# Kernel optimization log

Hardware: AMD Instinct MI355X
Metric: run time of the kernel (lower is better)

The kernel has to match this reference:

```python
import math
import jax, jax.numpy as jnp
from jax import lax

D_MODEL = 2048
BATCH = 4
SEQ = 2048
DEPTH = 2
DEC_BATCH = 128
DEC_SEQ = 8

MIX_WIDTH = D_MODEL
M_WIDTH = MIX_WIDTH // 2
M_HEADS = 4
M_DK = M_WIDTH // M_HEADS
M_DV = M_WIDTH // M_HEADS
S_WIDTH = MIX_WIDTH - M_WIDTH
S_HEADDIM = 64
S_HEADS = S_WIDTH // S_HEADDIM
S_GROUPS = 2
S_STATE = 128
S_CONV = 4
S_CONV_DIM = S_WIDTH + 2 * S_GROUPS * S_STATE
D_FF = ((8 * D_MODEL) // 3 + 127) // 128 * 128
FFN_CONV = 3
CHUNK = 64
ALPHA = (2 * DEPTH) ** 0.25
BETA = (8 * DEPTH) ** -0.25
LN_EPS = 1e-5
GN_EPS = 1e-6
SPLIT_SIZES = (M_WIDTH, M_WIDTH, M_WIDTH, M_WIDTH, M_HEADS, M_HEADS, S_WIDTH, S_CONV_DIM, S_HEADS)
IN_DIM = M_WIDTH * 4 + M_HEADS * 2 + S_WIDTH + S_CONV_DIM + S_HEADS


def split_columns(u, sizes):
    idx = []
    acc = 0
    for s in sizes[:-1]:
        acc += s
        idx.append(acc)
    return jnp.split(u, idx, axis=-1)


def layer_norm(x, g, b):
    xf = x.astype(jnp.float32)
    mu = jnp.mean(xf, axis=-1, keepdims=True)
    var = jnp.mean(jnp.square(xf - mu), axis=-1, keepdims=True)
    return ((xf - mu) * lax.rsqrt(var + LN_EPS) * g + b).astype(x.dtype)


def causal_dwconv(xp, w, bias):
    K = w.shape[0]
    T = xp.shape[1] - K + 1
    out = xp[:, 0:T] * w[0]
    for j in range(1, K):
        out = out + xp[:, j:j + T] * w[j]
    return out + bias


def chunk_len(T):
    return CHUNK if T % CHUNK == 0 else T


def to_chunks(a, L):
    B, T = a.shape[0], a.shape[1]
    return jnp.moveaxis(a.reshape((B, T // L, L) + a.shape[2:]), 1, 0)


def from_chunks(a):
    nc, B, L = a.shape[0], a.shape[1], a.shape[2]
    return jnp.moveaxis(a, 0, 1).reshape((B, nc * L) + a.shape[3:])


def mlstm_chunk(carry, inp):
    C, n, m = carry
    q, k, v, ig, lf = inp
    L = q.shape[1]
    causal = jnp.tril(jnp.ones((L, L), dtype=bool))[None, :, :, None]
    b = jnp.cumsum(lf, axis=1)
    log_w = jnp.where(causal, b[:, :, None, :] - b[:, None, :, :] + ig[:, None, :, :], -jnp.inf)
    log_inter = b + m[:, None, :]
    m_t = jnp.maximum(log_inter, jnp.max(log_w, axis=2))
    w_intra = jnp.exp(log_w - m_t[:, :, None, :])
    w_inter = jnp.exp(log_inter - m_t)
    s = jnp.einsum('bthd,bshd->btsh', q, k) * w_intra
    num = jnp.einsum('btsh,bshe->bthe', s, v) + w_inter[..., None] * jnp.einsum('bthd,bhde->bthe', q, C)
    den = jnp.sum(s, axis=2) + w_inter * jnp.einsum('bthd,bhd->bth', q, n)
    h = num / jnp.maximum(jnp.abs(den), jnp.exp(-m_t))[..., None]
    m_end = m_t[:, -1]
    w_end = jnp.exp(b[:, -1:, :] - b + ig - m_end[:, None, :])
    decay = jnp.exp(b[:, -1] + m - m_end)
    C_new = decay[..., None, None] * C + jnp.einsum('bsh,bshd,bshe->bhde', w_end, k, v)
    n_new = decay[..., None] * n + jnp.einsum('bsh,bshd->bhd', w_end, k)
    return (C_new, n_new, m_end), h


def mlstm_mixer(q, k, v, o_pre, i_pre, f_pre, b_i, b_f, norm_w, C0, n0, m0):
    f32 = jnp.float32
    B, T = q.shape[0], q.shape[1]
    q = q.reshape(B, T, M_HEADS, M_DK).astype(f32)
    k = k.reshape(B, T, M_HEADS, M_DK).astype(f32) * (M_DK ** -0.5)
    v = v.reshape(B, T, M_HEADS, M_DV).astype(f32)
    ig = (i_pre + b_i).astype(f32)
    lf = jax.nn.log_sigmoid((f_pre + b_f).astype(f32))
    L = chunk_len(T)
    xs = (to_chunks(q, L), to_chunks(k, L), to_chunks(v, L), to_chunks(ig, L), to_chunks(lf, L))
    (C, n, m), h = lax.scan(mlstm_chunk, (C0.astype(f32), n0.astype(f32), m0.astype(f32)), xs)
    h = from_chunks(h)
    mu = jnp.mean(h, axis=-1, keepdims=True)
    var = jnp.mean(jnp.square(h - mu), axis=-1, keepdims=True)
    hn = ((h - mu) * lax.rsqrt(var + GN_EPS)).reshape(B, T, M_WIDTH) * norm_w.astype(f32)
    out = hn * jax.nn.sigmoid(o_pre.astype(f32))
    return out, C, n, m


def ssd_chunk(S, inp):
    xs, dt, a, Bm, Cm = inp
    L = xs.shape[1]
    causal = jnp.tril(jnp.ones((L, L), dtype=bool))[None, :, :, None, None]
    b = jnp.cumsum(a, axis=1)
    decay = jnp.exp(jnp.where(causal, b[:, :, None] - b[:, None], -jnp.inf))
    cb = jnp.einsum('btgn,bsgn->btsg', Cm, Bm)
    mw = cb[..., None] * decay * dt[:, None]
    y = jnp.einsum('btsgh,bsghp->btghp', mw, xs) + jnp.exp(b)[..., None] * jnp.einsum('btgn,bghpn->btghp', Cm, S)
    w_end = jnp.exp(b[:, -1:] - b) * dt
    S_new = jnp.exp(b[:, -1])[..., None, None] * S + jnp.einsum('bsgh,bsgn,bsghp->bghpn', w_end, Bm, xs)
    return S_new, y


def ssd_mixer(z, xbc, dt_pre, conv_w, conv_b, dt_bias, A_log, D_skip, norm_w, S0, conv0):
    f32 = jnp.float32
    B, T = z.shape[0], z.shape[1]
    HG = S_HEADS // S_GROUPS
    xp = jnp.concatenate([conv0.astype(xbc.dtype), xbc], axis=1)
    conv_new = xp[:, -(S_CONV - 1):]
    xbc = jax.nn.silu(causal_dwconv(xp, conv_w, conv_b)).astype(f32)
    xs, Bm, Cm = jnp.split(xbc, [S_WIDTH, S_WIDTH + S_GROUPS * S_STATE], axis=-1)
    xs = xs.reshape(B, T, S_GROUPS, HG, S_HEADDIM)
    Bm = Bm.reshape(B, T, S_GROUPS, S_STATE)
    Cm = Cm.reshape(B, T, S_GROUPS, S_STATE)
    dt = jax.nn.softplus(dt_pre.astype(f32) + dt_bias.astype(f32)).reshape(B, T, S_GROUPS, HG)
    A = -jnp.exp(A_log.astype(f32)).reshape(S_GROUPS, HG)
    a = dt * A
    L = chunk_len(T)
    S0 = S0.astype(f32).reshape(B, S_GROUPS, HG, S_HEADDIM, S_STATE)
    inp = (to_chunks(xs, L), to_chunks(dt, L), to_chunks(a, L), to_chunks(Bm, L), to_chunks(Cm, L))
    S, y = lax.scan(ssd_chunk, S0, inp)
    y = from_chunks(y) + D_skip.astype(f32).reshape(S_GROUPS, HG)[..., None] * xs
    g = (y.reshape(B, T, S_WIDTH) * jax.nn.silu(z.astype(f32))).reshape(B, T, S_GROUPS, S_WIDTH // S_GROUPS)
    g = g * lax.rsqrt(jnp.mean(jnp.square(g), axis=-1, keepdims=True) + GN_EPS)
    out = g.reshape(B, T, S_WIDTH) * norm_w.astype(f32)
    return out, S.reshape(B, S_HEADS, S_HEADDIM, S_STATE), conv_new


def conv_ffn(x, w_up, conv_w, conv_b, w_down, buf):
    up = x @ w_up
    xp = jnp.concatenate([buf.astype(up.dtype), up], axis=1)
    buf_new = xp[:, -(FFN_CONV - 1):]
    c = causal_dwconv(xp, conv_w, conv_b)
    g, val = jnp.split(c, 2, axis=-1)
    return (jax.nn.silu(g) * val) @ w_down, buf_new


def layer(x, st, p):
    C0, n0, m0, S0, sconv0, fconv0 = st
    (w_in, b_i, b_f, m_norm_w, s_conv_w, s_conv_b, dt_bias, A_log, D_skip, s_norm_w, w_out,
     ln1_g, ln1_b, w_up, f_conv_w, f_conv_b, w_down, ln2_g, ln2_b) = p
    u = x @ w_in
    q, k, v, o_pre, i_pre, f_pre, z, xbc, dt_pre = split_columns(u, SPLIT_SIZES)
    h_m, C, n, m = mlstm_mixer(q, k, v, o_pre, i_pre, f_pre, b_i, b_f, m_norm_w, C0, n0, m0)
    h_s, S, sconv = ssd_mixer(z, xbc, dt_pre, s_conv_w, s_conv_b, dt_bias, A_log, D_skip, s_norm_w, S0, sconv0)
    mix = jnp.concatenate([h_m, h_s], axis=-1).astype(x.dtype) @ w_out
    x = layer_norm(ALPHA * x + mix, ln1_g, ln1_b)
    f, fconv = conv_ffn(x, w_up, f_conv_w, f_conv_b, w_down, fconv0)
    x = layer_norm(ALPHA * x + f, ln2_g, ln2_b)
    return x, (C, n, m, S, sconv, fconv)


def trunk(x, states, params):
    new = [[] for _ in states]
    for l in range(DEPTH):
        st_l = tuple(s[l] for s in states)
        p_l = tuple(w[l] for w in params)
        x, ns = layer(x, st_l, p_l)
        for j in range(len(ns)):
            new[j].append(ns[j])
    return x, tuple(jnp.stack(a, axis=0) for a in new)


def setup_inputs(seed: int = 0) -> dict:
    key = jax.random.key(seed)
    ks = iter(jax.random.split(key, 40))
    f32 = jnp.float32

    def nrm(shape, scale):
        return scale * jax.random.normal(next(ks), shape, f32)

    x_prompt = nrm((BATCH, SEQ, D_MODEL), 1.0)
    x_sample = nrm((DEC_BATCH, DEC_SEQ, D_MODEL), 1.0)
    state_mlstm_C = nrm((DEPTH, DEC_BATCH, M_HEADS, M_DK, M_DV), 0.5)
    state_mlstm_n = nrm((DEPTH, DEC_BATCH, M_HEADS, M_DK), 0.5)
    state_mlstm_m = nrm((DEPTH, DEC_BATCH, M_HEADS), 1.0)
    state_ssm = nrm((DEPTH, DEC_BATCH, S_HEADS, S_HEADDIM, S_STATE), 0.5)
    state_ssm_conv = nrm((DEPTH, DEC_BATCH, S_CONV - 1, S_CONV_DIM), 1.0)
    state_ffn_conv = nrm((DEPTH, DEC_BATCH, FFN_CONV - 1, 2 * D_FF), 1.0)
    w_in = nrm((DEPTH, D_MODEL, IN_DIM), D_MODEL ** -0.5)
    mlstm_b_i = nrm((DEPTH, M_HEADS), 0.1)
    mlstm_b_f = jnp.linspace(3.0, 6.0, M_HEADS, dtype=f32)[None, :] + nrm((DEPTH, M_HEADS), 0.1)
    mlstm_norm_w = 1.0 + nrm((DEPTH, M_WIDTH), 0.02)
    ssm_conv_w = nrm((DEPTH, S_CONV, S_CONV_DIM), S_CONV ** -0.5)
    ssm_conv_b = nrm((DEPTH, S_CONV_DIM), 0.02)
    dt0 = jnp.exp(jax.random.uniform(next(ks), (DEPTH, S_HEADS), f32, math.log(1e-3), math.log(1e-1)))
    ssm_dt_bias = dt0 + jnp.log(-jnp.expm1(-dt0))
    ssm_A_log = jnp.log(jax.random.uniform(next(ks), (DEPTH, S_HEADS), f32, 1.0, 16.0))
    ssm_D = 1.0 + nrm((DEPTH, S_HEADS), 0.1)
    ssm_norm_w = 1.0 + nrm((DEPTH, S_WIDTH), 0.02)
    w_out = nrm((DEPTH, MIX_WIDTH, D_MODEL), BETA * MIX_WIDTH ** -0.5)
    ln1_g = 1.0 + nrm((DEPTH, D_MODEL), 0.02)
    ln1_b = nrm((DEPTH, D_MODEL), 0.02)
    ffn_w_up = nrm((DEPTH, D_MODEL, 2 * D_FF), D_MODEL ** -0.5)
    ffn_conv_w = nrm((DEPTH, FFN_CONV, 2 * D_FF), FFN_CONV ** -0.5)
    ffn_conv_b = nrm((DEPTH, 2 * D_FF), 0.02)
    ffn_w_down = nrm((DEPTH, D_FF, D_MODEL), BETA * D_FF ** -0.5)
    ln2_g = 1.0 + nrm((DEPTH, D_MODEL), 0.02)
    ln2_b = nrm((DEPTH, D_MODEL), 0.02)
    return {'x_prompt': x_prompt, 'x_sample': x_sample,
            'state_mlstm_C': state_mlstm_C, 'state_mlstm_n': state_mlstm_n, 'state_mlstm_m': state_mlstm_m,
            'state_ssm': state_ssm, 'state_ssm_conv': state_ssm_conv, 'state_ffn_conv': state_ffn_conv,
            'w_in': w_in, 'mlstm_b_i': mlstm_b_i, 'mlstm_b_f': mlstm_b_f, 'mlstm_norm_w': mlstm_norm_w,
            'ssm_conv_w': ssm_conv_w, 'ssm_conv_b': ssm_conv_b, 'ssm_dt_bias': ssm_dt_bias,
# ... rest of the reference not shown
```

## Files before the change

### kernel.hip

```cpp
#include <hip/hip_runtime.h>
#include <hip/hip_cooperative_groups.h>
#include <cstdio>
namespace cg = cooperative_groups;

#ifndef MK_MULTI
#define MK_MULTI 0
#endif
#ifndef PROBE_REP
#define PROBE_REP -99
#endif
#ifndef PROBE_SYNCS
#define PROBE_SYNCS 0
#endif

#define DEV __device__ __forceinline__
#define LAS __attribute__((address_space(3)))
typedef unsigned short bf16_t;
typedef short bf16x8 __attribute__((ext_vector_type(8)));
typedef float f32x4 __attribute__((ext_vector_type(4)));
typedef float f32x2 __attribute__((ext_vector_type(2)));
typedef unsigned u32x4 __attribute__((ext_vector_type(4)));
typedef unsigned u32x2 __attribute__((ext_vector_type(2)));

constexpr int D = 2048, NPR = 8192, NSM = 1024, NTOK = 9216, INP = 6912, IN_DIM = 6680, DFF = 5504, DFF2 = 11008;
constexpr int UQ = 0, UK = 1024, UV = 2048, UO = 3072, UZ = 4096, UXS = 5120, UIG = 6656, UFG = 6660, UDT = 6664;
constexpr int NTHR = 512;
constexpr int LDS_BYTES = 136 * 1024;
constexpr float ALPHA = 1.41421356237309515f;

constexpr size_t O_YP = 0;
constexpr size_t O_YS = O_YP + (size_t)4 * 2048 * 2048;
constexpr size_t O_PC = O_YS + (size_t)128 * 8 * 2048;
constexpr size_t O_PN = O_PC + (size_t)2 * 4 * 4 * 256 * 256;
constexpr size_t O_PM = O_PN + (size_t)2 * 4 * 4 * 256;
constexpr size_t O_PS = O_PM + (size_t)2 * 4 * 4;
constexpr size_t O_PSC = O_PS + (size_t)2 * 4 * 16 * 64 * 128;
constexpr size_t O_PFC = O_PSC + (size_t)2 * 4 * 3 * 1536;
constexpr size_t O_SC = O_PFC + (size_t)2 * 4 * 2 * DFF2;
constexpr size_t O_SN = O_SC + (size_t)2 * 128 * 4 * 256 * 256;
constexpr size_t O_SM = O_SN + (size_t)2 * 128 * 4 * 256;
constexpr size_t O_SS = O_SM + (size_t)2 * 128 * 4;
constexpr size_t O_SSC = O_SS + (size_t)2 * 128 * 16 * 64 * 128;
constexpr size_t O_SFC = O_SSC + (size_t)2 * 128 * 3 * 1536;

constexpr size_t WS_WIN = 0;
constexpr size_t WS_WOUT = WS_WIN + (size_t)2 * INP * D * 2;
constexpr size_t WS_WUP = WS_WOUT + (size_t)2 * D * D * 2;
constexpr size_t WS_WDN = WS_WUP + (size_t)2 * DFF2 * D * 2;
constexpr size_t WS_XB = WS_WDN + (size_t)2 * D * DFF * 2;
constexpr size_t WS_XF = WS_XB + (size_t)NTOK * D * 2;
constexpr size_t WS_U = WS_XF + (size_t)NTOK * D * 4;
constexpr size_t WS_MIXIN = WS_U + (size_t)NTOK * INP * 2;
constexpr size_t WS_MIXF = WS_MIXIN + (size_t)NTOK * D * 2;
constexpr size_t WS_UP = WS_MIXF + (size_t)NTOK * D * 4;
constexpr size_t WS_ACT = WS_UP + (size_t)NTOK * DFF2 * 2;
constexpr size_t WS_PART = WS_ACT + (size_t)NTOK * DFF * 2;
constexpr size_t WS_SMALL = WS_PART + (size_t)8 * NSM * D * 4;
constexpr size_t WS_DBUF = WS_UP;
constexpr size_t WS_SBUF = WS_UP + (size_t)512 * 65536 * 4;
constexpr size_t WS_CT = WS_ACT;
constexpr size_t WS_ST = WS_ACT + (size_t)512 * 65536 * 2;
static_assert(WS_SBUF + (size_t)2048 * 8192 * 4 <= WS_ACT, "alias");
static_assert(WS_ST + (size_t)2048 * 8192 * 2 <= WS_PART, "alias");
constexpr size_t WS_NLOC = WS_SMALL;
constexpr size_t WS_NST = WS_NLOC + (size_t)512 * 256 * 4;
constexpr size_t WS_GSTAT = WS_NST + (size_t)512 * 256 * 4;
constexpr size_t WS_MST = WS_GSTAT + 4096;
constexpr size_t WS_SBSUM = WS_MST + 4096;
constexpr size_t WS_BAR = WS_SBSUM + 8192;
constexpr size_t WS_END = WS_BAR + 16384;

struct P {
    const float* x_prompt; const float* x_sample; const float* st_C; const float* st_n; const float* st_m; const float* st_ssm; const float* st_sconv; const float* st_fconv;
    const float* w_in; const float* b_i; const float* b_f; const float* m_norm_w; const float* s_conv_w; const float* s_conv_b; const float* dt_bias; const float* A_log; const float* D_skip;
    const float* s_norm_w; const float* w_out; const float* ln1_g; const float* ln1_b; const float* w_up; const float* f_conv_w; const float* f_conv_b; const float* w_down; const float* ln2_g; const float* ln2_b;
    float* out; unsigned char* ws; int ph_lo, ph_hi;
};

DEV float bf2f(bf16_t v) { return __uint_as_float(((unsigned)v) << 16); }
DEV bf16_t f2bf(float f) { unsigned u = __float_as_uint(f); u += 0x7FFFu + ((u >> 16) & 1u); return (bf16_t)(u >> 16); }
DEV unsigned pk2(float lo, float hi) { return (unsigned)f2bf(lo) | ((unsigned)f2bf(hi) << 16); }
DEV float bflo(unsigned w) { return __uint_as_float(w << 16); }
DEV float bfhi(unsigned w) { return __uint_as_float(w & 0xffff0000u); }
// ... 172 lines not shown
            PG8_STAGE(PG8_SB(1, 1), b3 + hstep, voffB);
            PG8_WAIT_V(6); PG8_BAR; PG8_MMA(1, 1, At, B1); PG8_BAR;
        }
        E(acc, cur, wr, wc, fr, fq);
        if (!has_next) break;
#pragma unroll
        for (int a = 0; a < 2; ++a)
#pragma unroll
            for (int b = 0; b < 2; ++b)
#pragma unroll
                for (int m = 0; m < 4; ++m)
#pragma unroll
                    for (int n = 0; n < 2; ++n) acc[a][b][m][n] = (f32x4){0.f, 0.f, 0.f, 0.f};
        cur = nxt; cA = nA; cB = nB; ++ui;
    }
    PG8_WAIT_V(0);
    if (wr == 0) PG8_BAR;
    PG8_BAR;
#undef PG8_SA
#undef PG8_SB
#undef PG8_STAGE
#undef PG8_LDA
#undef PG8_LDB
#undef PG8_MMA
#undef PG8_WAIT_V
#undef PG8_WAIT_L
#undef PG8_BAR
#undef PG8_SCHED
}
}

DEV int win_srccol(int n) { return n < 4096 ? n : (n < 6656 ? n + 8 : (n < 6664 ? n - 2560 : (n < 6680 ? n : -1))); }
DEV void transpose_tile(const float* __restrict__ src, int srcN, bf16_t* __restrict__ dst, int K, int n0, int k0, int mode, float* tile) {
    const int tid = threadIdx.x;
#pragma unroll
    for (int i = 0; i < 2; ++i) {
        const int kk = (tid >> 4) + 32 * i, nn4 = (tid & 15) * 4, n = n0 + nn4;
        const int sc = mode ? win_srccol(n) : n;
        f32x4 v = (f32x4){0.f, 0.f, 0.f, 0.f};
        if (sc >= 0) v = *(const f32x4*)(src + (size_t)(k0 + kk) * srcN + sc);
        if (mode && n >= 1024 && n < 2048) v = v * 0.0625f;
        tile[kk * 65 + nn4 + 0] = v[0]; tile[kk * 65 + nn4 + 1] = v[1]; tile[kk * 65 + nn4 + 2] = v[2]; tile[kk * 65 + nn4 + 3] = v[3];
    }
    __syncthreads();
    {
        const int nn = tid >> 3, kk8 = (tid & 7) * 8;
        u32x4 w;
        w.x = pk2(tile[(kk8 + 0) * 65 + nn], tile[(kk8 + 1) * 65 + nn]); w.y = pk2(tile[(kk8 + 2) * 65 + nn], tile[(kk8 + 3) * 65 + nn]);
        w.z = pk2(tile[(kk8 + 4) * 65 + nn], tile[(kk8 + 5) * 65 + nn]); w.w = pk2(tile[(kk8 + 6) * 65 + nn], tile[(kk8 + 7) * 65 + nn]);
        *(u32x4*)(dst + (size_t)(n0 + nn) * K + k0 + kk8) = w;
    }
    __syncthreads();
}
DEV void phase_prologue(const P& p, unsigned char* lds) {
    float* tile = (float*)lds;
    constexpr int T_WIN = (INP / 64) * (D / 64), T_WOUT = (D / 64) * (D / 64), T_WUP = (DFF2 / 64) * (D / 64), T_WDN = (D / 64) * (DFF / 64);
    constexpr int T_L = T_WIN + T_WOUT + T_WUP + T_WDN, T_X = NTOK * D / 4096;
    const int total = 2 * T_L + T_X;
    for (int u = blockIdx.x; u < total; u += gridDim.x) {
        if (u < 2 * T_L) {
            const int l = u / T_L; int r = u % T_L;
            if (r < T_WIN) { const int nt = r / (D / 64), kt = r % (D / 64);
                transpose_tile(p.w_in + (size_t)l * D * IN_DIM, IN_DIM, (bf16_t*)(p.ws + WS_WIN) + (size_t)l * INP * D, D, nt * 64, kt * 64, 1, tile); }
            else if ((r -= T_WIN) < T_WOUT) { const int nt = r / (D / 64), kt = r % (D / 64);
                transpose_tile(p.w_out + (size_t)l * D * D, D, (bf16_t*)(p.ws + WS_WOUT) + (size_t)l * D * D, D, nt * 64, kt * 64, 0, tile); }
            else if ((r -= T_WOUT) < T_WUP) { const int nt = r / (D / 64), kt = r % (D / 64);
                transpose_tile(p.w_up + (size_t)l * D * DFF2, DFF2, (bf16_t*)(p.ws + WS_WUP) + (size_t)l * DFF2 * D, D, nt * 64, kt * 64, 0, tile); }
            else { r -= T_WUP; const int nt = r / (DFF / 64), kt = r % (DFF / 64);
                transpose_tile(p.w_down + (size_t)l * DFF * D, D, (bf16_t*)(p.ws + WS_WDN) + (size_t)l * D * DFF, DFF, nt * 64, kt * 64, 0, tile); }
        } else {
            const size_t e = (size_t)(u - 2 * T_L) * 4096 + threadIdx.x * 8;
            const float* s = e < (size_t)NPR * D ? p.x_prompt + e : p.x_sample + (e - (size_t)NPR * D);
            const f32x4 a = *(const f32x4*)s, b = *(const f32x4*)(s + 4);
            u32x4 w; w.x = pk2(a[0], a[1]); w.y = pk2(a[2], a[3]); w.z = pk2(b[0], b[1]); w.w = pk2(b[2], b[3]);
            *(u32x4*)((bf16_t*)(p.ws + WS_XB) + e) = w;
        }
    }
}

DEV void mlstm_local(const P& p, int l, int unit, unsigned char* lds) {
    const int bh = unit >> 5, c = unit & 31, b = bh >> 2, h = bh & 3;
    int tid_ = threadIdx.x; asm volatile("" : "+v"(tid_)); const int tid = tid_, lane = tid & 63, w = tid >> 6, fr = lane & 15, fq = lane >> 4;
    const bf16_t* U = (const bf16_t*)(p.ws + WS_U) + (size_t)(b * 2048 + c * 64) * INP;
    float* wsh = (float*)lds;
    bf16_t* KW = (bf16_t*)(lds + 1024);
    bf16_t* V = KW + 64 * 272;
    float* gstat = (float*)(p.ws + WS_GSTAT);
    if (w == 0) {
        const float ig = bf2f(U[(size_t)lane * INP + UIG + h]) + p.b_i[l * 4 + h];
        const float lf = logsigf_(bf2f(U[(size_t)lane * INP + UFG + h]) + p.b_f[l * 4 + h]);
        const float bs = wave_incl_sum(lf, lane);
        const float a = ig - bs;
        const float amax = wave_max(a);
        const float bsum = __shfl(bs, 63);
        wsh[lane] = expf(a - amax);
        if (lane == 0) { gstat[(bh * 32 + c) * 2] = bsum; gstat[(bh * 32 + c) * 2 + 1] = bsum + amax; }
    }
    __syncthreads();
#pragma unroll
    for (int i = 0; i < 4; ++i) {
        const int it = tid + 512 * i, s_ = it >> 5, d8 = (it & 31) * 8;
        const uint4 kv = *(const uint4*)(U + (size_t)s_ * INP + UK + h * 256 + d8);
// ... 56 lines not shown
#pragma unroll 1
    for (int cb = 0; cb < 32; cb += 8) {
        uint4 xx[8];
#pragma unroll
        for (int j = 0; j < 8; ++j) xx[j] = *(const uint4*)(Dp + (size_t)(cb + j) * 65536);
#pragma unroll
        for (int j = 0; j < 8; ++j) {
            const int c = cb + j;
            const float a = fA[c], bq = fB[c];
            float xf[8]; unpack8(xx[j], xf);
#pragma unroll
            for (int i = 0; i < 8; ++i) run[i] = a * run[i] + bq * xf[i];
            u32x4 wv; wv.x = pk2(run[0], run[1]); wv.y = pk2(run[2], run[3]); wv.z = pk2(run[4], run[5]); wv.w = pk2(run[6], run[7]);
            *(u32x4*)(Cp + (size_t)c * 65536) = wv;
        }
    }
    {
        float* o = p.out + O_PC + (size_t)(l * 16 + bh) * 65536;
        const int e = (int)(e0 >> 8), d0 = (int)(e0 & 255);
#pragma unroll
        for (int i = 0; i < 8; ++i) o[(d0 + i) * 256 + e] = run[i];
    }
    if (slab == 0 && tid < 256) {
        float r = 0.f;
        const float* nl = (const float*)(p.ws + WS_NLOC) + (size_t)bh * 32 * 256 + tid;
        float* ns = (float*)(p.ws + WS_NST) + (size_t)bh * 32 * 256 + tid;
        for (int c = 0; c < 32; ++c) { r = fA[c] * r + fB[c] * nl[c * 256]; ns[c * 256] = r; }
        p.out[O_PN + (size_t)(l * 16 + bh) * 256 + tid] = r;
    }
    __syncthreads();
}

DEV void ssd_scan(const P& p, int l, int unit, unsigned char* lds) {
    int tid_ = threadIdx.x; asm volatile("" : "+v"(tid_)); const int bhd = unit >> 1, slab = unit & 1, tid = tid_;
    float* dec = (float*)lds;
    if (tid < 32) dec[tid] = expf(((const float*)(p.ws + WS_SBSUM))[bhd * 32 + tid]);
    __syncthreads();
    const size_t e0 = (size_t)slab * 4096 + tid * 8;
    float run[8];
#pragma unroll
    for (int i = 0; i < 8; ++i) run[i] = 0.f;
    const float* Sp = (const float*)(p.ws + WS_SBUF) + (size_t)bhd * 32 * 8192 + e0;
    bf16_t* Tp = (bf16_t*)(p.ws + WS_ST) + (size_t)bhd * 32 * 8192 + e0;
#pragma unroll 1
    for (int cb = 0; cb < 32; cb += 8) {
        f32x4 xx[8][2];
#pragma unroll
        for (int j = 0; j < 8; ++j) { xx[j][0] = __builtin_nontemporal_load((const f32x4*)(Sp + (size_t)(cb + j) * 8192)); xx[j][1] = __builtin_nontemporal_load((const f32x4*)(Sp + (size_t)(cb + j) * 8192 + 4)); }
#pragma unroll
        for (int j = 0; j < 8; ++j) {
            const int c = cb + j;
            const float a = dec[c];
#pragma unroll
            for (int i = 0; i < 4; ++i) { run[i] = a * run[i] + xx[j][0][i]; run[4 + i] = a * run[4 + i] + xx[j][1][i]; }
            u32x4 wv; wv.x = pk2(run[0], run[1]); wv.y = pk2(run[2], run[3]); wv.z = pk2(run[4], run[5]); wv.w = pk2(run[6], run[7]);
            *(u32x4*)(Tp + (size_t)c * 8192) = wv;
        }
    }
    float* o = p.out + O_PS + (size_t)(l * 64 + bhd) * 8192 + e0;
    *(f32x4*)o = (f32x4){run[0], run[1], run[2], run[3]}; *(f32x4*)(o + 4) = (f32x4){run[4], run[5], run[6], run[7]};
    __syncthreads();
}

DEV void convstate_copy(const P& p, int l, int unit) {
    const bf16_t* Ub = (const bf16_t*)(p.ws + WS_U);
    int tid_ = threadIdx.x; asm volatile("" : "+v"(tid_));
    for (int i = tid_; i < 3 * 1536; i += NTHR) {
        const int j = i / 1536, ch = i % 1536;
        if (unit < 4) p.out[O_PSC + ((size_t)(l * 4 + unit) * 3 + j) * 1536 + ch] = bf2f(Ub[(size_t)(unit * 2048 + 2045 + j) * INP + UXS + ch]);
        else { const int b = unit - 4; p.out[O_SSC + ((size_t)(l * 128 + b) * 3 + j) * 1536 + ch] = bf2f(Ub[(size_t)(NPR + b * 8 + 5 + j) * INP + UXS + ch]); }
    }
}

DEV void mlstm_out(const P& p, int l, int unit, unsigned char* lds) {
    const int bh = unit >> 5, c = unit & 31, b = bh >> 2, h = bh & 3;
    int tid_ = threadIdx.x; asm volatile("" : "+v"(tid_)); const int tid = tid_, lane = tid & 63, w = tid >> 6, fr = lane & 15, fq = lane >> 4;
    const int r0 = b * 2048 + c * 64;
    const bf16_t* U = (const bf16_t*)(p.ws + WS_U) + (size_t)r0 * INP;
    bf16_t* Qs = (bf16_t*)lds;
    bf16_t* Ks = Qs + 64 * 264;
    bf16_t* V = Ks + 64 * 264;
    bf16_t* Ss = V + 64 * 272;
    float* fl = (float*)(lds + 113664);
    float* bsh = fl; float* ash = fl + 64; float* mth = fl + 128; float* wint = fl + 192; float* rdn = fl + 256; float* qn = fl + 320; float* nprev = fl + 384; float* red = fl + 640;
    float* stat = fl + 1152;
    if (w == 0) {
        const float ig = bf2f(U[(size_t)lane * INP + UIG + h]) + p.b_i[l * 4 + h];
        const float lf = logsigf_(bf2f(U[(size_t)lane * INP + UFG + h]) + p.b_f[l * 4 + h]);
        const float bs = wave_incl_sum(lf, lane);
        const float a = ig - bs;
        const float cm = wave_incl_max(a, lane);
        const float mprev = c > 0 ? ((const float*)(p.ws + WS_MST))[bh * 32 + c - 1] : 0.f;
        const float mt = bs + fmaxf(mprev, cm);
// ... 130 lines not shown
    for (int j = 0; j < 4; ++j) {
        const int back = 3 - j;
        if (tpos - back >= 0) {
            const uint4 x = *(const uint4*)(Urow - (size_t)back * INP + UXS + ch8);
            float xf[8]; unpack8(x, xf);
            const f32x4 w0 = *(const f32x4*)(cw + j * 1536 + ch8), w1 = *(const f32x4*)(cw + j * 1536 + ch8 + 4);
            o[0] += w0[0] * xf[0]; o[1] += w0[1] * xf[1]; o[2] += w0[2] * xf[2]; o[3] += w0[3] * xf[3];
            o[4] += w1[0] * xf[4]; o[5] += w1[1] * xf[5]; o[6] += w1[2] * xf[6]; o[7] += w1[3] * xf[7];
        }
    }
#pragma unroll
    for (int i = 0; i < 8; ++i) o[i] = siluf_(o[i]);
}

DEV void ssd_local(const P& p, int l, int unit, unsigned char* lds) {
    const int b = unit >> 6, g = (unit >> 5) & 1, c = unit & 31;
    int tid_ = threadIdx.x; asm volatile("" : "+v"(tid_)); const int tid = tid_, lane = tid & 63, w = tid >> 6, fr = lane & 15, fq = lane >> 4;
    const int r0 = b * 2048 + c * 64;
    const bf16_t* U = (const bf16_t*)(p.ws + WS_U) + (size_t)r0 * INP;
    bf16_t* XW = (bf16_t*)lds;
    bf16_t* Bmn = XW + 64 * 528;
    float* wsh = (float*)(lds + 86016);
    {
        const int head = g * 8 + w;
        const float dt = softplusf_(bf2f(U[(size_t)lane * INP + UDT + head]) + p.dt_bias[l * 16 + head]);
        const float a = -expf(p.A_log[l * 16 + head]) * dt;
        const float bs = wave_incl_sum(a, lane);
        const float bL = __shfl(bs, 63);
        wsh[w * 64 + lane] = expf(bL - bs) * dt;
        if (lane == 0) ((float*)(p.ws + WS_SBSUM))[(b * 16 + head) * 32 + c] = bL;
    }
    __syncthreads();
    const float* cw = p.s_conv_w + (size_t)l * 4 * 1536; const float* cb = p.s_conv_b + (size_t)l * 1536;
    for (int i = 0; i < 10; ++i) {
        const int it = tid + 512 * i, t = it / 80, gidx = it % 80;
        const int ch8 = gidx < 64 ? g * 512 + gidx * 8 : 1024 + g * 128 + (gidx - 64) * 8;
        float v[8];
        ssd_conv8(U + (size_t)t * INP, c * 64 + t, cw, cb, ch8, v);
        if (gidx < 64) { const float sc = wsh[(gidx >> 3) * 64 + t];
            u32x4 wv; wv.x = pk2(v[0] * sc, v[1] * sc); wv.y = pk2(v[2] * sc, v[3] * sc); wv.z = pk2(v[4] * sc, v[5] * sc); wv.w = pk2(v[6] * sc, v[7] * sc);
            *(u32x4*)(XW + t * 528 + gidx * 8) = wv; }
        else { u32x4 wv; wv.x = pk2(v[0], v[1]); wv.y = pk2(v[2], v[3]); wv.z = pk2(v[4], v[5]); wv.w = pk2(v[6], v[7]);
            *(u32x4*)(Bmn + t * 144 + (gidx - 64) * 8) = wv; }
    }
    __syncthreads();
    f32x4 acc[4][8];
#pragma unroll
    for (int m = 0; m < 4; ++m)
#pragma unroll
        for (int n = 0; n < 8; ++n) acc[m][n] = (f32x4){0.f, 0.f, 0.f, 0.f};
#pragma unroll
    for (int ks = 0; ks < 2; ++ks) {
        bf16x8 xf[4];
#pragma unroll
        for (int m = 0; m < 4; ++m) xf[m] = tr_frag(XW, 528, 32 * ks, 64 * w + 16 * m, lane);
#pragma unroll
        for (int n = 0; n < 8; ++n) { const bf16x8 bf_ = tr_frag(Bmn, 144, 32 * ks, 16 * n, lane);
#pragma unroll
            for (int m = 0; m < 4; ++m) acc[m][n] = mfma16(bf_, xf[m], acc[m][n]); }
    }
    float* Sp = (float*)(p.ws + WS_SBUF) + (size_t)((b * 16 + g * 8 + w) * 32 + c) * 8192;
#pragma unroll
    for (int m = 0; m < 4; ++m)
#pragma unroll
        for (int n = 0; n < 8; ++n) *(f32x4*)(Sp + (16 * m + fr) * 128 + 16 * n + fq * 4) = acc[m][n];
    __syncthreads();
}

DEV void ssd_out(const P& p, int l, int unit, unsigned char* lds) {
    const int b = unit >> 6, g = (unit >> 5) & 1, c = unit & 31;
    int tid_ = threadIdx.x; asm volatile("" : "+v"(tid_)); const int tid = tid_, lane = tid & 63, w = tid >> 6, fr = lane & 15, fq = lane >> 4;
    const int r0 = b * 2048 + c * 64;
    const bf16_t* U = (const bf16_t*)(p.ws + WS_U) + (size_t)r0 * INP;
    bf16_t* Xs = (bf16_t*)lds;
    bf16_t* Bm = Xs + 64 * 528;
    bf16_t* Cm = Bm + 64 * 136;
    float* CB = (float*)(lds + 102400);
    float* bsh = (float*)(lds + 119808);
    float* dtsh = bsh + 512;
    float* red = dtsh + 512;
    float* stat = red + 512;
    const int head = g * 8 + w;
    {
        const float dt = softplusf_(bf2f(U[(size_t)lane * INP + UDT + head]) + p.dt_bias[l * 16 + head]);
        const float a = -expf(p.A_log[l * 16 + head]) * dt;
        const float bs = wave_incl_sum(a, lane);
        bsh[w * 64 + lane] = bs; dtsh[w * 64 + lane] = dt;
    }
    const float* cw = p.s_conv_w + (size_t)l * 4 * 1536; const float* cb = p.s_conv_b + (size_t)l * 1536;
    for (int i = 0; i < 12; ++i) {
        const int it = tid + 512 * i, t = it / 96, gidx = it % 96;
        const int ch8 = gidx < 64 ? g * 512 + gidx * 8 : (gidx < 80 ? 1024 + g * 128 + (gidx - 64) * 8 : 1280 + g * 128 + (gidx - 80) * 8);
        float v[8];
        ssd_conv8(U + (size_t)t * INP, c * 64 + t, cw, cb, ch8, v);
        u32x4 wv; wv.x = pk2(v[0], v[1]); wv.y = pk2(v[2], v[3]); wv.z = pk2(v[4], v[5]); wv.w = pk2(v[6], v[7]);
        if (gidx < 64) *(u32x4*)(Xs + t * 528 + gidx * 8) = wv;
        else if (gidx < 80) *(u32x4*)(Bm + t * 136 + (gidx - 64) * 8) = wv;
        else *(u32x4*)(Cm + t * 136 + (gidx - 80) * 8) = wv;
    }
    __syncthreads();
    {
        const int mt_ = w >> 1, nt0 = (w & 1) * 2;
        f32x4 cacc[2] = {(f32x4){0.f, 0.f, 0.f, 0.f}, (f32x4){0.f, 0.f, 0.f, 0.f}};
#pragma unroll
        for (int k0 = 0; k0 < 128; k0 += 32) {
            const bf16x8 a = *(const bf16x8*)(Cm + (16 * mt_ + fr) * 136 + k0 + fq * 8);
#pragma unroll
            for (int n = 0; n < 2; ++n) { const bf16x8 bb = *(const bf16x8*)(Bm + (16 * (nt0 + n) + fr) * 136 + k0 + fq * 8); cacc[n] = mfma16(a, bb, cacc[n]); }
        }
#pragma unroll
        for (int n = 0; n < 2; ++n)
#pragma unroll
            for (int j = 0; j < 4; ++j) CB[(16 * mt_ + fq * 4 + j) * 68 + 16 * (nt0 + n) + fr] = cacc[n][j];
    }
    __syncthreads();
    f32x4 acc1[4][4], acc2[4][4];
#pragma unroll
    for (int m = 0; m < 4; ++m)
#pragma unroll
        for (int n = 0; n < 4; ++n) { acc1[m][n] = (f32x4){0.f, 0.f, 0.f, 0.f}; acc2[m][n] = (f32x4){0.f, 0.f, 0.f, 0.f}; }
#pragma unroll
    for (int ks = 0; ks < 2; ++ks) {
        bf16x8 xf[4];
#pragma unroll
        for (int n = 0; n < 4; ++n) xf[n] = tr_frag(Xs, 528, 32 * ks, 64 * w + 16 * n, lane);
#pragma unroll
        for (int m = 0; m < 4; ++m) {
            if (ks * 32 > 16 * m + 15) continue;
// ... 453 lines not shown
            xb_add(&bar[XB_XGEN(b.x)], 1u);
            asm volatile("s_waitcnt vmcnt(0)" ::: "memory");
        } else {
            XB_SPIN(xb_ld(&bar[XB_XGEN(b.x)]) == gen, bar);
            __builtin_amdgcn_fence(__ATOMIC_ACQUIRE, "agent");
            asm volatile("s_waitcnt vmcnt(0)" ::: "memory");
        }
    }
    __syncthreads();
}

constexpr int NPHASE = 21;
DEV void run_phase(const P& p, int l, int q, unsigned char* lds) {
    int bid = blockIdx.x, G = gridDim.x; asm volatile("" : "+s"(bid), "+s"(G));
    if (q == 0) {
        pg8::Gemm g{(const bf16_t*)(p.ws + WS_XB), (const bf16_t*)(p.ws + WS_WIN) + (size_t)l * INP * D, NTOK, INP, D};
        pg8::StaticOrder S; S.init(NTOK, INP, D, G, bid);
        pg8::EpiBf16 E{(bf16_t*)(p.ws + WS_U), INP, nullptr};
        pg8::gemm_phase<pg8::EpiBf16, pg8::StaticOrder>((LAS unsigned char*)lds, g, S, E);
    } else if (q == 1) {
        const int par = bid & 1;
#pragma unroll 1
        for (int half = 0; half < 2; ++half) {
            if ((half ^ par) == 0) {
                for (int u = bid; u < 512; u += G) smp_mlstm(p, l, u, lds);
                for (int u = bid; u < 256; u += G) smp_ssd(p, l, u, lds);
            } else {
                for (int u = bid; u < 512; u += G) mlstm_local(p, l, u, lds);
                for (int u = bid; u < 256; u += G) ssd_local(p, l, u, lds);
            }
        }
    } else if (q == 2) {
        for (int u = bid; u < 256; u += G) mlstm_scan(p, l, u, lds);
        for (int u = bid; u < 128; u += G) ssd_scan(p, l, u, lds);
        for (int u = bid; u < 132; u += G) convstate_copy(p, l, u);
    } else if (q == 3) {
        for (int u = bid; u < 512; u += G) mlstm_out(p, l, u, lds);
        for (int u = bid; u < 256; u += G) ssd_out(p, l, u, lds);
    } else if (q == 4) {
        pg8::Gemm g{(const bf16_t*)(p.ws + WS_MIXIN), (const bf16_t*)(p.ws + WS_WOUT) + (size_t)l * D * D, NTOK, D, D};
        pg8::EpiBf16 E{(bf16_t*)(p.ws + WS_MIXF), D, (float*)(p.ws + WS_PART)};
        if (G == 256) { pg8::TailSplitOrder S; S.init(D, bid); pg8::gemm_phase<pg8::EpiBf16, pg8::TailSplitOrder>((LAS unsigned char*)lds, g, S, E); }
        else { pg8::StaticOrder S; S.init(NTOK, D, D, G, bid); pg8::gemm_phase<pg8::EpiBf16, pg8::StaticOrder>((LAS unsigned char*)lds, g, S, E); }
    } else if (q == 5) {
        phase_ln(p, l, 0);
    } else if (q == 6) {
        pg8::Gemm g{(const bf16_t*)(p.ws + WS_XB), (const bf16_t*)(p.ws + WS_WUP) + (size_t)l * DFF2 * D, NTOK, DFF2, D};
        pg8::StaticOrder S; S.init(NTOK, DFF2, D, G, bid);
        pg8::EpiBf16 E{(bf16_t*)(p.ws + WS_UP), DFF2, nullptr};
        pg8::gemm_phase<pg8::EpiBf16, pg8::StaticOrder>((LAS unsigned char*)lds, g, S, E);
    } else if (q == 7) {
        phase_ffn_gate(p, l);
    } else if (q == 8) {
        pg8::Gemm g{(const bf16_t*)(p.ws + WS_ACT), (const bf16_t*)(p.ws + WS_WDN) + (size_t)l * D * DFF, NTOK, D, DFF};
        pg8::EpiBf16 E{(bf16_t*)(p.ws + WS_MIXF), D, (float*)(p.ws + WS_PART)};
        if (G == 256) { pg8::TailSplitOrder S; S.init(DFF, bid); pg8::gemm_phase<pg8::EpiBf16, pg8::TailSplitOrder>((LAS unsigned char*)lds, g, S, E); }
        else { pg8::StaticOrder S; S.init(NTOK, D, DFF, G, bid); pg8::gemm_phase<pg8::EpiBf16, pg8::StaticOrder>((LAS unsigned char*)lds, g, S, E); }
    } else {
        phase_ln(p, l, 1);
    }
}
#if MK_MULTI
template <int T> __global__ void __launch_bounds__(NTHR, 2) k_unit(P p) {
    extern __shared__ __attribute__((aligned(16))) unsigned char lds[];
    const int l = p.ph_lo; int bid = blockIdx.x, G = gridDim.x;
    if (T == 11) for (int u = bid; u < 512; u += G) smp_mlstm(p, l, u, lds);
    if (T == 12) for (int u = bid; u < 256; u += G) smp_ssd(p, l, u, lds);
    if (T == 13) for (int u = bid; u < 512; u += G) mlstm_local(p, l, u, lds);
    if (T == 14) for (int u = bid; u < 256; u += G) ssd_local(p, l, u, lds);
    if (T == 31) for (int u = bid; u < 512; u += G) mlstm_out(p, l, u, lds);
    if (T == 32) for (int u = bid; u < 256; u += G) ssd_out(p, l, u, lds);
    if (T == 21) for (int u = bid; u < 256; u += G) mlstm_scan(p, l, u, lds);
    if (T == 22) for (int u = bid; u < 128; u += G) ssd_scan(p, l, u, lds);
}
template <int Q> __global__ void __launch_bounds__(NTHR, 2) k_phase(P p) {
    extern __shared__ __attribute__((aligned(16))) unsigned char lds[];
    if (Q < 0) phase_prologue(p, lds); else run_phase(p, p.ph_lo, Q, lds);
}
#else
__global__ void __launch_bounds__(NTHR, 2) mk_fwd(P p) {
    extern __shared__ __attribute__((aligned(16))) unsigned char lds[];
    cg::grid_group grid = cg::this_grid();
    if (p.ph_hi < 0) grid.sync();
    if (threadIdx.x < 4) ((unsigned*)(lds + LDS_BYTES - 16))[threadIdx.x] = 0u;
    __syncthreads();
    (void)xcd_barrier_post((unsigned*)(p.ws + WS_BAR), (volatile LAS unsigned*)(lds + LDS_BYTES - 16));
#define GSYNC() do { XcdBarrier b_; b_.bar = (unsigned*)(p.ws + WS_BAR); b_.x = xb_xcc_id(); b_.st = (volatile LAS unsigned*)(lds + LDS_BYTES - 16); xcd_barrier(b_); } while (0)
    phase_prologue(p, lds);
#pragma unroll 1
    for (int l = 0; l < 2; ++l) {
        GSYNC(); run_phase(p, l, 0, lds);
        GSYNC(); run_phase(p, l, 1, lds);
        GSYNC(); run_phase(p, l, 2, lds);
        GSYNC(); run_phase(p, l, 3, lds);
        GSYNC(); run_phase(p, l, 4, lds);
        GSYNC(); run_phase(p, l, 5, lds);
        GSYNC(); run_phase(p, l, 6, lds);
        GSYNC(); run_phase(p, l, 7, lds);
        GSYNC(); run_phase(p, l, 8, lds);
        GSYNC(); run_phase(p, l, 9, lds);
    }
    for (int i = 0; i < PROBE_SYNCS; ++i) GSYNC();
}
#endif

extern "C" void kernel_launch(void* const* d_in, const int* in_sizes, int n_in, void* d_out, int out_size, void* d_ws, size_t ws_size, hipStream_t stream) {
// ... 53 lines not shown
```

Measured before the change: 3.093 ms.

## Cache conv outputs, widen prologue transpose tiles, split SSD scan finer

The weight-transpose prologue now handles 128x64 tiles, issuing four nontemporal f32x4 loads per thread before writing LDS, which halves the tile count and gives more loads in flight. The SSD local phase writes the convolved x/B/C rows as bf16 into a workspace buffer that aliases the XF region, so the SSD output phase reads them back instead of redoing the depthwise convolution. The SSD state scan is split into four slabs per head instead of two, giving 256 work units for more parallelism. The risks are that the XF alias must not be live during these phases, the larger transpose tile needs more LDS, and the new buffer adds extra global writes.

```diff
diff --git a/kernel.hip b/kernel.hip
--- a/kernel.hip
+++ b/kernel.hip
@@ -49,6 +49,7 @@
 constexpr size_t WS_WDN = WS_WUP + (size_t)2 * DFF2 * D * 2;
 constexpr size_t WS_XB = WS_WDN + (size_t)2 * D * DFF * 2;
 constexpr size_t WS_XF = WS_XB + (size_t)NTOK * D * 2;
+constexpr size_t WS_XBC = WS_XF;
 constexpr size_t WS_U = WS_XF + (size_t)NTOK * D * 4;
 constexpr size_t WS_MIXIN = WS_U + (size_t)NTOK * INP * 2;
 constexpr size_t WS_MIXF = WS_MIXIN + (size_t)NTOK * D * 2;
@@ -287,42 +288,48 @@
 
 DEV int win_srccol(int n) { return n < 4096 ? n : (n < 6656 ? n + 8 : (n < 6664 ? n - 2560 : (n < 6680 ? n : -1))); }
 DEV void transpose_tile(const float* __restrict__ src, int srcN, bf16_t* __restrict__ dst, int K, int n0, int k0, int mode, float* tile) {
-    const int tid = threadIdx.x;
+    int tid_ = threadIdx.x; asm volatile("" : "+v"(tid_)); const int tid = tid_;
+    f32x4 v[4];
+#pragma unroll
+    for (int i = 0; i < 4; ++i) {
+        const int kk = (tid >> 5) + 16 * i, nn4 = (tid & 31) * 4, n = n0 + nn4;
+        const int sc = mode ? win_srccol(n) : n;
+        v[i] = (f32x4){0.f, 0.f, 0.f, 0.f};
+        if (sc >= 0) v[i] = __builtin_nontemporal_load((const f32x4*)(src + (size_t)(k0 + kk) * srcN + sc));
+        if (mode && n >= 1024 && n < 2048) v[i] = v[i] * 0.0625f;
+    }
+#pragma unroll
+    for (int i = 0; i < 4; ++i) {
+        const int kk = (tid >> 5) + 16 * i, nn4 = (tid & 31) * 4;
+        tile[kk * 129 + nn4 + 0] = v[i][0]; tile[kk * 129 + nn4 + 1] = v[i][1]; tile[kk * 129 + nn4 + 2] = v[i][2]; tile[kk * 129 + nn4 + 3] = v[i][3];
+    }
+    __syncthreads();
 #pragma unroll
     for (int i = 0; i < 2; ++i) {
-        const int kk = (tid >> 4) + 32 * i, nn4 = (tid & 15) * 4, n = n0 + nn4;
-        const int sc = mode ? win_srccol(n) : n;
-        f32x4 v = (f32x4){0.f, 0.f, 0.f, 0.f};
-        if (sc >= 0) v = *(const f32x4*)(src + (size_t)(k0 + kk) * srcN + sc);
-        if (mode && n >= 1024 && n < 2048) v = v * 0.0625f;
-        tile[kk * 65 + nn4 + 0] = v[0]; tile[kk * 65 + nn4 + 1] = v[1]; tile[kk * 65 + nn4 + 2] = v[2]; tile[kk * 65 + nn4 + 3] = v[3];
-    }
-    __syncthreads();
-    {
-        const int nn = tid >> 3, kk8 = (tid & 7) * 8;
+        const int ch = tid + 512 * i, nn = ch >> 3, kk8 = (ch & 7) * 8;
         u32x4 w;
-        w.x = pk2(tile[(kk8 + 0) * 65 + nn], tile[(kk8 + 1) * 65 + nn]); w.y = pk2(tile[(kk8 + 2) * 65 + nn], tile[(kk8 + 3) * 65 + nn]);
-        w.z = pk2(tile[(kk8 + 4) * 65 + nn], tile[(kk8 + 5) * 65 + nn]); w.w = pk2(tile[(kk8 + 6) * 65 + nn], tile[(kk8 + 7) * 65 + nn]);
+        w.x = pk2(tile[(kk8 + 0) * 129 + nn], tile[(kk8 + 1) * 129 + nn]); w.y = pk2(tile[(kk8 + 2) * 129 + nn], tile[(kk8 + 3) * 129 + nn]);
+        w.z = pk2(tile[(kk8 + 4) * 129 + nn], tile[(kk8 + 5) * 129 + nn]); w.w = pk2(tile[(kk8 + 6) * 129 + nn], tile[(kk8 + 7) * 129 + nn]);
         *(u32x4*)(dst + (size_t)(n0 + nn) * K + k0 + kk8) = w;
     }
     __syncthreads();
 }
 DEV void phase_prologue(const P& p, unsigned char* lds) {
     float* tile = (float*)lds;
-    constexpr int T_WIN = (INP / 64) * (D / 64), T_WOUT = (D / 64) * (D / 64), T_WUP = (DFF2 / 64) * (D / 64), T_WDN = (D / 64) * (DFF / 64);
+    constexpr int T_WIN = (INP / 128) * (D / 64), T_WOUT = (D / 128) * (D / 64), T_WUP = (DFF2 / 128) * (D / 64), T_WDN = (D / 128) * (DFF / 64);
     constexpr int T_L = T_WIN + T_WOUT + T_WUP + T_WDN, T_X = NTOK * D / 4096;
     const int total = 2 * T_L + T_X;
     for (int u = blockIdx.x; u < total; u += gridDim.x) {
         if (u < 2 * T_L) {
             const int l = u / T_L; int r = u % T_L;
             if (r < T_WIN) { const int nt = r / (D / 64), kt = r % (D / 64);
-                transpose_tile(p.w_in + (size_t)l * D * IN_DIM, IN_DIM, (bf16_t*)(p.ws + WS_WIN) + (size_t)l * INP * D, D, nt * 64, kt * 64, 1, tile); }
+                transpose_tile(p.w_in + (size_t)l * D * IN_DIM, IN_DIM, (bf16_t*)(p.ws + WS_WIN) + (size_t)l * INP * D, D, nt * 128, kt * 64, 1, tile); }
             else if ((r -= T_WIN) < T_WOUT) { const int nt = r / (D / 64), kt = r % (D / 64);
-                transpose_tile(p.w_out + (size_t)l * D * D, D, (bf16_t*)(p.ws + WS_WOUT) + (size_t)l * D * D, D, nt * 64, kt * 64, 0, tile); }
+                transpose_tile(p.w_out + (size_t)l * D * D, D, (bf16_t*)(p.ws + WS_WOUT) + (size_t)l * D * D, D, nt * 128, kt * 64, 0, tile); }
             else if ((r -= T_WOUT) < T_WUP) { const int nt = r / (D / 64), kt = r % (D / 64);
-                transpose_tile(p.w_up + (size_t)l * D * DFF2, DFF2, (bf16_t*)(p.ws + WS_WUP) + (size_t)l * DFF2 * D, D, nt * 64, kt * 64, 0, tile); }
+                transpose_tile(p.w_up + (size_t)l * D * DFF2, DFF2, (bf16_t*)(p.ws + WS_WUP) + (size_t)l * DFF2 * D, D, nt * 128, kt * 64, 0, tile); }
             else { r -= T_WUP; const int nt = r / (DFF / 64), kt = r % (DFF / 64);
-                transpose_tile(p.w_down + (size_t)l * DFF * D, D, (bf16_t*)(p.ws + WS_WDN) + (size_t)l * D * DFF, DFF, nt * 64, kt * 64, 0, tile); }
+                transpose_tile(p.w_down + (size_t)l * DFF * D, D, (bf16_t*)(p.ws + WS_WDN) + (size_t)l * D * DFF, DFF, nt * 128, kt * 64, 0, tile); }
         } else {
             const size_t e = (size_t)(u - 2 * T_L) * 4096 + threadIdx.x * 8;
             const float* s = e < (size_t)NPR * D ? p.x_prompt + e : p.x_sample + (e - (size_t)NPR * D);
@@ -445,33 +452,27 @@
 }
 
 DEV void ssd_scan(const P& p, int l, int unit, unsigned char* lds) {
-    int tid_ = threadIdx.x; asm volatile("" : "+v"(tid_)); const int bhd = unit >> 1, slab = unit & 1, tid = tid_;
+    int tid_ = threadIdx.x; asm volatile("" : "+v"(tid_)); const int bhd = unit >> 2, slab = unit & 3, tid = tid_;
     float* dec = (float*)lds;
     if (tid < 32) dec[tid] = expf(((const float*)(p.ws + WS_SBSUM))[bhd * 32 + tid]);
     __syncthreads();
-    const size_t e0 = (size_t)slab * 4096 + tid * 8;
-    float run[8];
-#pragma unroll
-    for (int i = 0; i < 8; ++i) run[i] = 0.f;
+    const size_t e0 = (size_t)slab * 2048 + tid * 4;
+    f32x4 run = (f32x4){0.f, 0.f, 0.f, 0.f};
     const float* Sp = (const float*)(p.ws + WS_SBUF) + (size_t)bhd * 32 * 8192 + e0;
     bf16_t* Tp = (bf16_t*)(p.ws + WS_ST) + (size_t)bhd * 32 * 8192 + e0;
 #pragma unroll 1
     for (int cb = 0; cb < 32; cb += 8) {
-        f32x4 xx[8][2];
-#pragma unroll
-        for (int j = 0; j < 8; ++j) { xx[j][0] = __builtin_nontemporal_load((const f32x4*)(Sp + (size_t)(cb + j) * 8192)); xx[j][1] = __builtin_nontemporal_load((const f32x4*)(Sp + (size_t)(cb + j) * 8192 + 4)); }
+        f32x4 xx[8];
+#pragma unroll
+        for (int j = 0; j < 8; ++j) xx[j] = __builtin_nontemporal_load((const f32x4*)(Sp + (size_t)(cb + j) * 8192));
 #pragma unroll
         for (int j = 0; j < 8; ++j) {
-            const int c = cb + j;
-            const float a = dec[c];
-#pragma unroll
-            for (int i = 0; i < 4; ++i) { run[i] = a * run[i] + xx[j][0][i]; run[4 + i] = a * run[4 + i] + xx[j][1][i]; }
-            u32x4 wv; wv.x = pk2(run[0], run[1]); wv.y = pk2(run[2], run[3]); wv.z = pk2(run[4], run[5]); wv.w = pk2(run[6], run[7]);
-            *(u32x4*)(Tp + (size_t)c * 8192) = wv;
-        }
-    }
-    float* o = p.out + O_PS + (size_t)(l * 64 + bhd) * 8192 + e0;
-    *(f32x4*)o = (f32x4){run[0], run[1], run[2], run[3]}; *(f32x4*)(o + 4) = (f32x4){run[4], run[5], run[6], run[7]};
+            run = run * dec[cb + j] + xx[j];
+            u32x2 wv; wv.x = pk2(run[0], run[1]); wv.y = pk2(run[2], run[3]);
+            *(u32x2*)(Tp + (size_t)(cb + j) * 8192) = wv;
+        }
+    }
+    *(f32x4*)(p.out + O_PS + (size_t)(l * 64 + bhd) * 8192 + e0) = run;
     __syncthreads();
 }
 
@@ -668,11 +669,14 @@
     }
     __syncthreads();
     const float* cw = p.s_conv_w + (size_t)l * 4 * 1536; const float* cb = p.s_conv_b + (size_t)l * 1536;
-    for (int i = 0; i < 10; ++i) {
-        const int it = tid + 512 * i, t = it / 80, gidx = it % 80;
-        const int ch8 = gidx < 64 ? g * 512 + gidx * 8 : 1024 + g * 128 + (gidx - 64) * 8;
+    bf16_t* XBC = (bf16_t*)(p.ws + WS_XBC) + (size_t)r0 * 1536;
+    for (int i = 0; i < 12; ++i) {
+        const int it = tid + 512 * i, t = it / 96, gidx = it % 96;
+        const int ch8 = gidx < 64 ? g * 512 + gidx * 8 : (gidx < 80 ? 1024 + g * 128 + (gidx - 64) * 8 : 1280 + g * 128 + (gidx - 80) * 8);
         float v[8];
         ssd_conv8(U + (size_t)t * INP, c * 64 + t, cw, cb, ch8, v);
+        { u32x4 wr_; wr_.x = pk2(v[0], v[1]); wr_.y = pk2(v[2], v[3]); wr_.z = pk2(v[4], v[5]); wr_.w = pk2(v[6], v[7]); *(u32x4*)(XBC + (size_t)t * 1536 + ch8) = wr_; }
+        if (gidx >= 80) continue;
         if (gidx < 64) { const float sc = wsh[(gidx >> 3) * 64 + t];
             u32x4 wv; wv.x = pk2(v[0] * sc, v[1] * sc); wv.y = pk2(v[2] * sc, v[3] * sc); wv.z = pk2(v[4] * sc, v[5] * sc); wv.w = pk2(v[6] * sc, v[7] * sc);
             *(u32x4*)(XW + t * 528 + gidx * 8) = wv; }
@@ -723,13 +727,12 @@
         const float bs = wave_incl_sum(a, lane);
         bsh[w * 64 + lane] = bs; dtsh[w * 64 + lane] = dt;
     }
-    const float* cw = p.s_conv_w + (size_t)l * 4 * 1536; const float* cb = p.s_conv_b + (size_t)l * 1536;
+    const bf16_t* XBC = (const bf16_t*)(p.ws + WS_XBC) + (size_t)r0 * 1536;
+#pragma unroll
     for (int i = 0; i < 12; ++i) {
         const int it = tid + 512 * i, t = it / 96, gidx = it % 96;
         const int ch8 = gidx < 64 ? g * 512 + gidx * 8 : (gidx < 80 ? 1024 + g * 128 + (gidx - 64) * 8 : 1280 + g * 128 + (gidx - 80) * 8);
-        float v[8];
-        ssd_conv8(U + (size_t)t * INP, c * 64 + t, cw, cb, ch8, v);
-        u32x4 wv; wv.x = pk2(v[0], v[1]); wv.y = pk2(v[2], v[3]); wv.z = pk2(v[4], v[5]); wv.w = pk2(v[6], v[7]);
+        const u32x4 wv = *(const u32x4*)(XBC + (size_t)t * 1536 + ch8);
         if (gidx < 64) *(u32x4*)(Xs + t * 528 + gidx * 8) = wv;
         else if (gidx < 80) *(u32x4*)(Bm + t * 136 + (gidx - 64) * 8) = wv;
         else *(u32x4*)(Cm + t * 136 + (gidx - 80) * 8) = wv;
@@ -1249,7 +1252,7 @@
         }
     } else if (q == 2) {
         for (int u = bid; u < 256; u += G) mlstm_scan(p, l, u, lds);
-        for (int u = bid; u < 128; u += G) ssd_scan(p, l, u, lds);
+        for (int u = bid; u < 256; u += G) ssd_scan(p, l, u, lds);
         for (int u = bid; u < 132; u += G) convstate_copy(p, l, u);
     } else if (q == 3) {
         for (int u = bid; u < 512; u += G) mlstm_out(p, l, u, lds);
@@ -1288,7 +1291,7 @@
     if (T == 31) for (int u = bid; u < 512; u += G) mlstm_out(p, l, u, lds);
     if (T == 32) for (int u = bid; u < 256; u += G) ssd_out(p, l, u, lds);
     if (T == 21) for (int u = bid; u < 256; u += G) mlstm_scan(p, l, u, lds);
-    if (T == 22) for (int u = bid; u < 128; u += G) ssd_scan(p, l, u, lds);
+    if (T == 22) for (int u = bid; u < 256; u += G) ssd_scan(p, l, u, lds);
 }
 template <int Q> __global__ void __launch_bounds__(NTHR, 2) k_phase(P p) {
     extern __shared__ __attribute__((aligned(16))) unsigned char lds[];
```

New measurement: 3.040 ms. No clear change (-1.7%).
